# Optimization experiments

Hardware: AMD Instinct MI355X
Metric: run time of the kernel (lower is better)

The kernel has to match this reference:

```python
import math
import jax
import jax.numpy as jnp
from jax import lax

D_MODEL = 1024
BATCH = 4
SEQ = 8192
DEPTH = 2
DEC_BATCH = 32
DEC_SEQ = 4
PAST_LEN = 16384

N_AB_LAYERS = (DEPTH + 1) // 2
N_C_LAYERS = DEPTH // 2
MIX_WIDTH = D_MODEL
POOL_WIDTH = MIX_WIDTH // 2
POOL_WINDOWS = (2, 4, 8, 16)
POOL_GROUP = POOL_WIDTH // len(POOL_WINDOWS)
POOL_STATE = max(POOL_WINDOWS) - 1
SSM_WIDTH = MIX_WIDTH - POOL_WIDTH
SSM_GROUP = 16
SSM_GROUPS = SSM_WIDTH // SSM_GROUP
SSM_STATE = 64
SSM_CHUNK = 128
ATT_HEADS = 16
HEAD_DIM = 64
ATT_WIDTH = ATT_HEADS * HEAD_DIM
DILATED_PATTERNS = ((128, 1), (512, 4), (2048, 16))
MAX_WINDOW = max(w for w, _ in DILATED_PATTERNS)
ATT_BLOCK = 128
FFN_HIDDEN = -(-(8 * D_MODEL) // (3 * 256)) * 256
RMS_EPS = 1e-6


def rms_norm(x, g):
    xf = x.astype(jnp.float32)
    y = xf * lax.rsqrt(jnp.mean(xf * xf, axis=-1, keepdims=True) + RMS_EPS)
    return (y * g.astype(jnp.float32)).astype(x.dtype)


def swiglu_ffn(x, w_gate, w_up, w_down):
    return (jax.nn.silu(x @ w_gate) * (x @ w_up)) @ w_down


def pool_mixer(u, prev, pos, w_grp, scale):
    b, t, c = u.shape
    ext = jnp.concatenate([prev.astype(u.dtype), u], axis=1)
    cs = jnp.pad(jnp.cumsum(ext.astype(jnp.float32), axis=1), ((0, 0), (1, 0), (0, 0)))
    uf = u.astype(jnp.float32)
    lo = POOL_STATE + 1
    groups = []
    for g, w in enumerate(POOL_WINDOWS):
        sl = slice(g * POOL_GROUP, (g + 1) * POOL_GROUP)
        win_sum = cs[:, lo:lo + t, sl] - cs[:, lo - w:lo - w + t, sl]
        count = jnp.minimum(pos + 1, w).astype(jnp.float32)[None, :, None]
        groups.append(win_sum / count - uf[..., sl])
    d = jnp.stack(groups, axis=2)
    y = jnp.einsum('btgc,gce->btge', d, w_grp.astype(jnp.float32)).reshape(b, t, c)
    return y * scale.astype(jnp.float32), ext[:, -POOL_STATE:]


def _linear_recurrence_combine(e1, e2):
    a1, b1 = e1
    a2, b2 = e2
    return a1 * a2, a2 * b1 + b2


def s5_mixer(u, h0, lam_re, lam_im, log_dt, b_re, b_im, c_re, c_im, d_skip):
    b, t, c = u.shape
    f32 = jnp.float32
    lam = lax.complex(lam_re.astype(f32), lam_im.astype(f32))
    dt = jnp.exp(log_dt.astype(f32))[:, None]
    lam_bar = jnp.exp(lam * dt)
    b_mat = lax.complex(b_re.astype(f32), b_im.astype(f32))
    b_bar = ((lam_bar - 1.0) / lam)[..., None] * b_mat
    c_mat = lax.complex(c_re.astype(f32), c_im.astype(f32))
    uf = u.astype(f32)
    chunk = math.gcd(t, SSM_CHUNK)
    u_chunks = jnp.moveaxis(uf.reshape(b, t // chunk, chunk, SSM_GROUPS, SSM_GROUP), 1, 0)

    def step(h, u_c):
        bu = jnp.einsum('gpi,bcgi->bcgp', b_bar, u_c.astype(jnp.complex64))
        bu = bu.at[:, 0].add(lam_bar * h)
        a = jnp.broadcast_to(lam_bar, bu.shape)
        _, hs = lax.associative_scan(_linear_recurrence_combine, (a, bu), axis=1)
        y_c = jnp.einsum('gip,bcgp->bcgi', c_mat, hs).real
        return hs[:, -1], y_c

    h_last, y_chunks = lax.scan(step, h0, u_chunks)
    y = jnp.moveaxis(y_chunks, 0, 1).reshape(b, t, c) + d_skip.astype(f32) * uf
    return y, h_last


def mixer_ab(xn, pool_prev, h0, pos, w_in, pool_w, pool_scale, lam_re, lam_im, log_dt,
             b_re, b_im, c_re, c_im, d_skip, w_glu, b_glu, w_out):
    proj = xn @ w_in
    u_pool, u_ssm = proj[..., :POOL_WIDTH], proj[..., POOL_WIDTH:]
    y_pool, pool_state = pool_mixer(u_pool, pool_prev, pos, pool_w, pool_scale)
    y_ssm, h_last = s5_mixer(u_ssm, h0, lam_re, lam_im, log_dt, b_re, b_im, c_re, c_im, d_skip)
    z = jax.nn.gelu(y_ssm)
    y_ssm = z * jax.nn.sigmoid(z @ w_glu.astype(jnp.float32) + b_glu.astype(jnp.float32))
    y = jnp.concatenate([y_pool, y_ssm], axis=-1).astype(xn.dtype) @ w_out
    return y, pool_state, h_last


def _softmax_stats(sc, valid):
    sc = jnp.where(valid, sc, -jnp.inf)
    m = jnp.max(sc, axis=-1, keepdims=True)
    p = jnp.exp(sc - m)
    l = jnp.sum(p, axis=-1)
    return p, l, m[..., 0] + jnp.log(l)


def _merge_patterns(outs, lses):
    w = jax.nn.softmax(jnp.stack(lses), axis=0)
    return jnp.sum(w[..., None] * jnp.stack(outs), axis=0)


def _to_strided(a, dil):
    b, s = a.shape[:2]
    a = a.reshape((b, s // dil, dil) + a.shape[2:])
    a = jnp.moveaxis(a, 2, 1)
    return a.reshape((b * dil, s // dil) + a.shape[3:])


def _from_strided(a, b, dil):
    n, l = a.shape[:2]
    a = a.reshape((b, dil, l) + a.shape[2:])
    a = jnp.moveaxis(a, 1, 2)
    return a.reshape((b, l * dil) + a.shape[3:])


def _split_qkv(xn, w_qkv):
    b, t, _ = xn.shape
    qkv = (xn @ w_qkv).reshape(b, t, 3, ATT_HEADS, HEAD_DIM)
    return qkv[:, :, 0], qkv[:, :, 1], qkv[:, :, 2]


def dilated_branch_prompt(q, k, v, window, dil):
    b, s, h, e = q.shape
    span = window // dil
    qs, ks, vs = _to_strided(q, dil), _to_strided(k, dil), _to_strided(v, dil)
    l_sub = qs.shape[1]
    nb = -(-l_sub // ATT_BLOCK)
    extra = nb * ATT_BLOCK - l_sub
    qs = jnp.pad(qs, ((0, 0), (0, extra), (0, 0), (0, 0)))
    ks = jnp.pad(ks, ((0, 0), (ATT_BLOCK, extra), (0, 0), (0, 0)))
    vs = jnp.pad(vs, ((0, 0), (ATT_BLOCK, extra), (0, 0), (0, 0)))
    qi = jnp.arange(ATT_BLOCK)[:, None]
    kj = jnp.arange(2 * ATT_BLOCK)[None, :]
    dist = ATT_BLOCK + qi - kj
    band = (dist >= 0) & (dist <= span)
    scale = HEAD_DIM ** -0.5

    def one_block(blk):
        start = blk * ATT_BLOCK
        qb = lax.dynamic_slice_in_dim(qs, start, ATT_BLOCK, axis=1)
        kb = lax.dynamic_slice_in_dim(ks, start, 2 * ATT_BLOCK, axis=1)
        vb = lax.dynamic_slice_in_dim(vs, start, 2 * ATT_BLOCK, axis=1)
        valid = band & (start - ATT_BLOCK + kj >= 0)
        sc = jnp.einsum('nqhe,nkhe->nhqk', qb, kb, preferred_element_type=jnp.float32) * scale
        p, den, lse = _softmax_stats(sc, valid)
        o = jnp.einsum('nhqk,nkhe->nqhe', p, vb.astype(jnp.float32)) / jnp.swapaxes(den, 1, 2)[..., None]
        return o, jnp.swapaxes(lse, 1, 2)

    o_blk, lse_blk = lax.map(one_block, jnp.arange(nb))
    n = qs.shape[0]
    o = jnp.moveaxis(o_blk, 0, 1).reshape(n, nb * ATT_BLOCK, h, e)[:, :l_sub]
    lse = jnp.moveaxis(lse_blk, 0, 1).reshape(n, nb * ATT_BLOCK, h)[:, :l_sub]
    return _from_strided(o, b, dil), _from_strided(lse, b, dil)


def mixer_c_prompt(xn, w_qkv, w_o):
    q, k, v = _split_qkv(xn, w_qkv)
    outs, lses = [], []
    for window, dil in DILATED_PATTERNS:
        o, lse = dilated_branch_prompt(q, k, v, window, dil)
        outs.append(o)
        lses.append(lse)
    b, t = xn.shape[:2]
    y = _merge_patterns(outs, lses).reshape(b, t, ATT_WIDTH).astype(xn.dtype) @ w_o
    keep = min(MAX_WINDOW, t)
    return y, k[:, -keep:], v[:, -keep:]


def mixer_c_sample(xn, cache_k, cache_v, w_qkv, w_o):
    q, k, v = _split_qkv(xn, w_qkv)
    b, t = xn.shape[:2]
    buf = cache_k.shape[1]
    kk = jnp.concatenate([cache_k, k.astype(cache_k.dtype)], axis=1)
    vv = jnp.concatenate([cache_v, v.astype(cache_v.dtype)], axis=1)
    scale = HEAD_DIM ** -0.5
    outs, lses = [], []
    for window, dil in DILATED_PATTERNS:
        span = window // dil
        idx = buf + jnp.arange(t)[:, None] - dil * jnp.arange(span + 1)[None, :]
        valid = idx >= 0
        idx = jnp.maximum(idx, 0)
        kg, vg = kk[:, idx], vv[:, idx]
        sc = jnp.einsum('bthe,btjhe->bhtj', q, kg, preferred_element_type=jnp.float32) * scale
        p, den, lse = _softmax_stats(sc, valid[None, None])
        o = jnp.einsum('bhtj,btjhe->bthe', p, vg.astype(jnp.float32)) / jnp.swapaxes(den, 1, 2)[..., None]
        outs.append(o)
        lses.append(jnp.swapaxes(lse, 1, 2))
    y = _merge_patterns(outs, lses).reshape(b, t, ATT_WIDTH).astype(xn.dtype) @ w_o
    return y, k, v


def setup_inputs(seed: int = 0) -> dict:
    key = jax.random.key(seed)
    ks = jax.random.split(key, 26)
    f32 = jnp.float32

    def nrm(k, shape, scale):
        return jax.random.normal(k, shape, f32) * scale

    buf = min(MAX_WINDOW, PAST_LEN)
    return {
        'x_prompt': nrm(ks[0], (BATCH, SEQ, D_MODEL), 1.0),
        'x_sample': nrm(ks[1], (DEC_BATCH, DEC_SEQ, D_MODEL), 1.0),
        'state_pool': nrm(ks[2], (N_AB_LAYERS, DEC_BATCH, POOL_STATE, POOL_WIDTH), 1.0),
        'state_s5': nrm(ks[3], (N_AB_LAYERS, DEC_BATCH, SSM_GROUPS, SSM_STATE, 2), 0.1),
        'cache_k': nrm(ks[4], (N_C_LAYERS, DEC_BATCH, buf, ATT_HEADS, HEAD_DIM), 1.0),
        'cache_v': nrm(ks[5], (N_C_LAYERS, DEC_BATCH, buf, ATT_HEADS, HEAD_DIM), 1.0),
        'norm_gains': 1.0 + nrm(ks[6], (DEPTH, 4, D_MODEL), 0.1),
        'ab_w_in': nrm(ks[7], (N_AB_LAYERS, D_MODEL, MIX_WIDTH), D_MODEL ** -0.5),
        'ab_pool_w': nrm(ks[8], (N_AB_LAYERS, len(POOL_WINDOWS), POOL_GROUP, POOL_GROUP), POOL_GROUP ** -0.5),
        'ab_pool_scale': 1.0 + nrm(ks[9], (N_AB_LAYERS, POOL_WIDTH), 0.1),
        'ab_lambda_re': -0.5 + nrm(ks[10], (N_AB_LAYERS, SSM_GROUPS, SSM_STATE), 0.01),
        'ab_lambda_im': math.pi * jnp.arange(SSM_STATE, dtype=f32) + nrm(ks[11], (N_AB_LAYERS, SSM_GROUPS, SSM_STATE), 0.01),
        'ab_log_dt': jax.random.uniform(ks[12], (N_AB_LAYERS, SSM_GROUPS), f32, math.log(1e-3), math.log(1e-1)),
        'ab_b_re': nrm(ks[13], (N_AB_LAYERS, SSM_GROUPS, SSM_STATE, SSM_GROUP), (2 * SSM_GROUP) ** -0.5),
        'ab_b_im': nrm(ks[14], (N_AB_LAYERS, SSM_GROUPS, SSM_STATE, SSM_GROUP), (2 * SSM_GROUP) ** -0.5),
        'ab_c_re': nrm(ks[15], (N_AB_LAYERS, SSM_GROUPS, SSM_GROUP, SSM_STATE), SSM_STATE ** -0.5),
        'ab_c_im': nrm(ks[16], (N_AB_LAYERS, SSM_GROUPS, SSM_GROUP, SSM_STATE), SSM_STATE ** -0.5),
        'ab_d': nrm(ks[17], (N_AB_LAYERS, SSM_WIDTH), 1.0),
        'ab_w_glu': nrm(ks[18], (N_AB_LAYERS, SSM_WIDTH, SSM_WIDTH), SSM_WIDTH ** -0.5),
        'ab_b_glu': nrm(ks[19], (N_AB_LAYERS, SSM_WIDTH), 0.01),
        'ab_w_out': nrm(ks[20], (N_AB_LAYERS, MIX_WIDTH, D_MODEL), MIX_WIDTH ** -0.5),
        'c_w_qkv': nrm(ks[21], (N_C_LAYERS, D_MODEL, 3 * ATT_WIDTH), D_MODEL ** -0.5),
# ... rest of the reference not shown
```

## Files before the change

kernel.hip:

```cpp
#include <hip/hip_runtime.h>
#include <hip/hip_cooperative_groups.h>
#include <cstdio>
#include <cstdint>
namespace cg = cooperative_groups;

#define LAS __attribute__((address_space(3)))
#define DI __device__ __forceinline__
typedef unsigned short bf16_t;
typedef short bf16x8 __attribute__((ext_vector_type(8)));
typedef short s16x4 __attribute__((ext_vector_type(4)));
typedef float f32x4 __attribute__((ext_vector_type(4)));
typedef unsigned u32x4 __attribute__((ext_vector_type(4)));
typedef unsigned u32x2 __attribute__((ext_vector_type(2)));
typedef __bf16 bf2_t __attribute__((ext_vector_type(2)));

constexpr int NP = 32768, NS = 128, NT = NP + NS, MT = 33024, DM = 1024, FF = 2816, TP = 8192;
constexpr float EPS = 1e-6f;
constexpr int LDS_BYTES = 131072;
constexpr size_t O_YP = 0, O_YS = 33554432, O_POOLP = 33685504, O_S5P = 33716224, O_KP = 33732608, O_VP = 42121216,
                 O_POOLS = 50509824, O_S5S = 50755584, O_KS = 50886656, O_VS = 51017728;
constexpr size_t MiB = 1u << 20;
constexpr size_t WS_WIN = 0, WS_WOUT = 2 * MiB, WS_WGLU = 4 * MiB, WS_WPOOL = 4 * MiB + 512 * 1024, WS_WO = 5 * MiB, WS_WQKV = 7 * MiB,
                 WS_GU0 = 13 * MiB, WS_GU1 = 24 * MiB, WS_DN0 = 35 * MiB, WS_DN1 = 41 * MiB, WS_BT1 = 47 * MiB, WS_BT2 = 51 * MiB,
                 WS_ROWSS = 57 * MiB, WS_USS = 60 * MiB, WS_LSE = 61 * MiB, WS_XN = 68 * MiB, WS_Y = 133 * MiB, WS_H = 198 * MiB,
                 WS_X = 328 * MiB;
constexpr size_t WS_AP = WS_X, WS_S = WS_X + 48 * MiB, WS_UPOOL = WS_X + 80 * MiB, WS_D = WS_X + 145 * MiB, WS_Z = WS_X + 178 * MiB,
                 WS_YCAT = WS_X + 211 * MiB;
constexpr size_t WS_HACT = WS_X;
constexpr size_t WS_Q = WS_X, WS_K = WS_X + 65 * MiB, WS_V = WS_X + 130 * MiB, WS_OP = WS_X + 195 * MiB, WS_ATT = WS_X + 389 * MiB;
constexpr size_t WS_END = WS_X + 454 * MiB;

struct Params { const float* in[26]; float* out; unsigned char* ws; int ph_lo, ph_hi; };

DI unsigned pk2(float lo, float hi) { bf2_t v; v.x = (__bf16)lo; v.y = (__bf16)hi; return __builtin_bit_cast(unsigned, v); }
DI float bflo(unsigned w) { return __uint_as_float(w << 16); }
DI float bfhi(unsigned w) { return __uint_as_float(w & 0xffff0000u); }
DI float bf2f(bf16_t b) { return __uint_as_float((unsigned)b << 16); }
DI float wave_sum(float v) {
#pragma unroll
    for (int o = 1; o < 64; o <<= 1) v += __shfl_xor(v, o);
    return v;
}
DI float wave_max(float v) {
#pragma unroll
    for (int o = 1; o < 64; o <<= 1) v = fmaxf(v, __shfl_xor(v, o));
    return v;
}
DI float sigmoidf_(float x) { return 1.0f / (1.0f + __expf(-x)); }
DI float gelu_tanh(float y) { const float u = 0.7978845608028654f * (y + 0.044715f * y * y * y); return y / (1.0f + __expf(-2.0f * u)); }
DI void sincos_acc(float a, float& s, float& c) {
    if (fabsf(a) < 0.5f) {
        const float a2 = a * a;
        s = a * (1.f - a2 * (1.f / 6.f) * (1.f - a2 * (1.f / 20.f) * (1.f - a2 * (1.f / 42.f))));
        c = 1.f - a2 * 0.5f * (1.f - a2 * (1.f / 12.f) * (1.f - a2 * (1.f / 30.f) * (1.f - a2 * (1.f / 56.f))));
    } else {
        float r = a * 0.15915494309189535f; r -= floorf(r);
        s = __builtin_amdgcn_sinf(r); c = __builtin_amdgcn_cosf(r);
    }
}
#define LDS_WAIT() asm volatile("s_waitcnt lgkmcnt(0)" ::: "memory")
#define VM_WAIT() asm volatile("s_waitcnt vmcnt(0)" ::: "memory")

constexpr int BM = 256, BK = 64, HALF = 128, NXCD = 8, WGM = 8;
typedef f32x4 Acc[2][2][4][2];
DI int lds_byte(int r, int c) { const int st = (r >> 4) * 2 + (c >> 5), rr = r & 15, cc = c & 31, ob = rr * 64 + cc * 2; return st * 1024 + (ob ^ (((ob >> 9) & 1) << 5)); }
DI void stage_rc(int b, int& R, int& C) { const int st = b / 1024, sb = b % 1024, swz = sb ^ (((sb >> 9) & 1) << 5); R = (st >> 1) * 16 + swz / 64; C = (st & 1) * 32 + (swz % 64) / 2; }

DI bool unit_next(int i, int G, int c, int nM, int nN, int& pm, int& pn) {
    const int nwg = nM * nN; const long L = (long)i * G + c; if (L >= nwg) return false;
    int wgid = (int)L; { const int q = nwg / NXCD, r = nwg % NXCD, xcd = wgid % NXCD, off = wgid / NXCD; wgid = (xcd < r ? xcd * (q + 1) : r * (q + 1) + (xcd - r) * q) + off; }
    const int nig = WGM * nN, gid = wgid / nig, fm = gid * WGM, gsz = (nM - fm) < WGM ? (nM - fm) : WGM;
    pm = fm + ((wgid % nig) % gsz); pn = (wgid % nig) / gsz; return true;
}

template <class Epi>
DI void gemm_tile(LAS unsigned char* lds, const bf16_t* A, int lda, const bf16_t* Bt, int ldb, int K, const Epi& E) {
    const int tid = threadIdx.x, wid = __builtin_amdgcn_readfirstlane(tid >> 6), lane = tid & 63, wr = wid >> 2, wc = wid & 3, fr = lane & 15, fq = lane >> 4;
    unsigned offA[2], offB[2];
#pragma unroll
    for (int i = 0; i < 2; ++i) { int R, C; stage_rc(tid * 16 + i * 8192, R, C); offA[i] = (unsigned)(R * lda + C) * 2u; offB[i] = (unsigned)(R * ldb + C) * 2u; }
    const unsigned ldsw = (unsigned)wid * 1024u;
    const size_t hA = (size_t)HALF * lda * 2, hB = (size_t)HALF * ldb * 2;
    const char* cA = (const char*)A; const char* cB = (const char*)Bt;
    const int aoff = lds_byte(wr * 64 + fr, fq * 8), boff = lds_byte(wc * 32 + fr, fq * 8);
#define SA(b, h) (((b) * 2 + (h)) * 16384)
#define SB(b, h) ((4 + (b) * 2 + (h)) * 16384)
#define STG(bufoff, gbase, voff) do { _Pragma("unroll") for (int _i = 0; _i < 2; ++_i) { unsigned _vo = (voff)[_i]; asm volatile("" : "+v"(_vo)); \
        __builtin_amdgcn_global_load_lds((const unsigned*)((gbase) + _vo), (LAS unsigned*)(lds + (bufoff) + ldsw + _i * 8192), 16, 0, 0); } } while (0)
#define STA(b, h, kt) STG(SA(b, h), cA + (h) * hA + (size_t)(kt) * 128, offA)
#define STB(b, h, kt) STG(SB(b, h), cB + (h) * hB + (size_t)(kt) * 128, offB)
#define LDA(dst, b, h) do { _Pragma("unroll") for (int m = 0; m < 4; ++m) _Pragma("unroll") for (int k = 0; k < 2; ++k) dst[m][k] = *(const LAS bf16x8*)(lds + SA(b, h) + aoff + m * 2048 + k * 1024); } while (0)
#define LDB(dst, b, h) do { _Pragma("unroll") for (int n = 0; n < 2; ++n) _Pragma("unroll") for (int k = 0; k < 2; ++k) dst[n][k] = *(const LAS bf16x8*)(lds + SB(b, h) + boff + n * 2048 + k * 1024); } while (0)
#define MMA(ai, bj, Af, Bf) do { __builtin_amdgcn_s_setprio(1); _Pragma("unroll") for (int m = 0; m < 4; ++m) _Pragma("unroll") for (int n = 0; n < 2; ++n) _Pragma("unroll") for (int k = 0; k < 2; ++k) \
        acc[ai][bj][m][n] = __builtin_amdgcn_mfma_f32_16x16x32_bf16(Bf[n][k], Af[m][k], acc[ai][bj][m][n], 0, 0, 0); __builtin_amdgcn_s_setprio(0); } while (0)
#define WAIT_V(n) asm volatile("s_waitcnt vmcnt(" #n ")" ::: "memory")
#define WAIT_L(n) asm volatile("s_waitcnt lgkmcnt(" #n ")" ::: "memory")
#define BAR __builtin_amdgcn_s_barrier()
#define SCHED __builtin_amdgcn_sched_barrier(0)
    Acc acc;
#pragma unroll
    for (int a = 0; a < 2; ++a)
#pragma unroll
        for (int b = 0; b < 2; ++b)
#pragma unroll
            for (int m = 0; m < 4; ++m)
#pragma unroll
                for (int n = 0; n < 2; ++n) acc[a][b][m][n] = (f32x4){0.f, 0.f, 0.f, 0.f};
    bf16x8 At[4][2], B0[2][2], B1[2][2];
    const int nt = K / BK;
    STB(0, 0, 0); STA(0, 0, 0); STB(0, 1, 0); STA(0, 1, 0);
    if (wr == 1) BAR;
    WAIT_V(4); BAR;
    STB(1, 0, 1); STA(1, 0, 1); STB(1, 1, 1);
    WAIT_V(6); BAR;
    for (int t = 0; t < nt - 2; t += 2) {
        LDB(B0, 0, 0); SCHED; LDA(At, 0, 0); STA(1, 1, t + 1);
        WAIT_L(8); BAR; WAIT_L(0); MMA(0, 0, At, B0); BAR; SCHED;
        LDB(B1, 0, 1); STB(0, 0, t + 2);
        BAR; WAIT_L(0); MMA(0, 1, At, B1); BAR;
        LDA(At, 0, 1); STA(0, 0, t + 2);
        BAR; WAIT_L(0); MMA(1, 0, At, B0); BAR; SCHED;
        STB(0, 1, t + 2);
        WAIT_V(6); BAR; MMA(1, 1, At, B1); BAR;
        LDB(B0, 1, 0); SCHED; LDA(At, 1, 0); STA(0, 1, t + 2);
        WAIT_L(8); BAR; WAIT_L(0); MMA(0, 0, At, B0); BAR; SCHED;
        LDB(B1, 1, 1); STB(1, 0, t + 3);
        BAR; WAIT_L(0); MMA(0, 1, At, B1); BAR;
        LDA(At, 1, 1); STA(1, 0, t + 3);
        BAR; WAIT_L(0); MMA(1, 0, At, B0); BAR; SCHED;
        STB(1, 1, t + 3);
        WAIT_V(6); BAR; MMA(1, 1, At, B1); BAR;
    }
    { LDB(B0, 0, 0); LDA(At, 0, 0); STA(1, 1, nt - 1);
      BAR; WAIT_L(0); MMA(0, 0, At, B0); BAR;
      LDB(B1, 0, 1); BAR; WAIT_L(0); MMA(0, 1, At, B1); BAR;
      LDA(At, 0, 1); WAIT_V(4); BAR; WAIT_L(0); MMA(1, 0, At, B0); MMA(1, 1, At, B1); BAR; }
    { LDB(B0, 1, 0); LDA(At, 1, 0); WAIT_V(2); BAR; WAIT_L(0); MMA(0, 0, At, B0); BAR;
      LDB(B1, 1, 1); WAIT_V(0); BAR; WAIT_L(0); MMA(0, 1, At, B1); BAR;
      LDA(At, 1, 1); BAR; WAIT_L(0); MMA(1, 0, At, B0); MMA(1, 1, At, B1); BAR; }
    if (wr == 0) BAR;
    E(acc, wr, wc, fr, fq);
    VM_WAIT();
#undef SA
#undef SB
#undef STG
#undef STA
#undef STB
#undef LDA
#undef LDB
#undef MMA
#undef WAIT_V
#undef WAIT_L
#undef BAR
#undef SCHED
}

#define EPI_ROWS(...) _Pragma("unroll") for (int ai = 0; ai < 2; ++ai) _Pragma("unroll") for (int m = 0; m < 4; ++m) { const int rr = ai * 128 + wr * 64 + m * 16 + fr; __VA_ARGS__ asm volatile("" ::: "memory"); }
#define EPI_COLS(...) _Pragma("unroll") for (int bj = 0; bj < 2; ++bj) _Pragma("unroll") for (int n = 0; n < 2; ++n) { const int cc = bj * 128 + wc * 32 + n * 16 + 4 * fq; const f32x4 v = acc[ai][bj][m][n]; __VA_ARGS__ }

struct EpiProj {
    float* upool; bf16_t* Ap; float* uss; int row0, col0;
    DI void operator()(const Acc& acc, int wr, int wc, int fr, int fq) const {
        if (col0 < 512) {
            EPI_ROWS(const size_t row = row0 + rr; EPI_COLS(*(f32x4*)(upool + row * 512 + col0 + cc) = v;))
        } else {
            EPI_ROWS(const int row = row0 + rr;
                EPI_COLS(const int c2 = col0 - 512 + cc; const int g = c2 >> 4, i = c2 & 15;
                    if (row < NP) { u32x2 w; w.x = pk2(v[0], v[1]); w.y = pk2(v[2], v[3]);
                        *(u32x2*)(Ap + ((size_t)g * 2048 + (row >> 4)) * 384 + 128 + (row & 15) * 16 + i) = w; }
                    else if (row < NT) { *(f32x4*)(uss + (size_t)(row - NP) * 512 + c2) = v; }))
        }
    }
};
// ... 217 lines not shown
            for (int qb = 0; qb < NQ; ++qb) { f32x4 a = (f32x4){0.f, 0.f, 0.f, 0.f};
                a = __builtin_amdgcn_mfma_f32_16x16x32_bf16(kf[kbl][0], qf[qb][0], a, 0, 0, 0);
                a = __builtin_amdgcn_mfma_f32_16x16x32_bf16(kf[kbl][1], qf[qb][1], a, 0, 0, 0); st[kbl][qb] = a; }
        bf16x8 pf[NQ];
#pragma unroll
        for (int qb = 0; qb < NQ; ++qb) {
            const int lq = l0 + 16 * qb + i; float mx = -INFINITY;
#pragma unroll
            for (int kbl = 0; kbl < 2; ++kbl)
#pragma unroll
                for (int r = 0; r < 4; ++r) { const int lk = kbase + 16 * kbl + 4 * g + r; const bool ok = (lk >= 0) && (lk <= lq) && (lq - lk <= 128);
                    const float s = ok ? st[kbl][qb][r] : -INFINITY; st[kbl][qb][r] = s; mx = fmaxf(mx, s); }
            mx = fmaxf(mx, __shfl_xor(mx, 16)); mx = fmaxf(mx, __shfl_xor(mx, 32));
            const float mn = fmaxf(mrun[qb], mx); const float alpha = __expf(mrun[qb] - mn); mrun[qb] = mn;
            float ps = 0.f;
#pragma unroll
            for (int kbl = 0; kbl < 2; ++kbl)
#pragma unroll
                for (int r = 0; r < 4; ++r) { const float pv = __expf(st[kbl][qb][r] - mn); st[kbl][qb][r] = pv; ps += pv; }
            lsum[qb] = lsum[qb] * alpha + ps;
#pragma unroll
            for (int db = 0; db < 4; ++db) o[qb][db] = o[qb][db] * alpha;
            u32x4 pw; pw.x = pk2(st[0][qb][0], st[0][qb][1]); pw.y = pk2(st[0][qb][2], st[0][qb][3]); pw.z = pk2(st[1][qb][0], st[1][qb][1]); pw.w = pk2(st[1][qb][2], st[1][qb][3]);
            pf[qb] = __builtin_bit_cast(bf16x8, pw);
        }
        s16x4 lo[4], hi[4];
        asm volatile("s_waitcnt vmcnt(0) lgkmcnt(0)\n\t"
                     "ds_read_b64_tr_b16 %0, %8\n\tds_read_b64_tr_b16 %1, %8 offset:32\n\tds_read_b64_tr_b16 %2, %8 offset:64\n\tds_read_b64_tr_b16 %3, %8 offset:96\n\t"
                     "ds_read_b64_tr_b16 %4, %8 offset:2304\n\tds_read_b64_tr_b16 %5, %8 offset:2336\n\tds_read_b64_tr_b16 %6, %8 offset:2368\n\tds_read_b64_tr_b16 %7, %8 offset:2400\n\t"
                     "s_waitcnt lgkmcnt(0)"
                     : "=&v"(lo[0]), "=&v"(lo[1]), "=&v"(lo[2]), "=&v"(lo[3]), "=&v"(hi[0]), "=&v"(hi[1]), "=&v"(hi[2]), "=&v"(hi[3]) : "v"(traddr) : "memory");
#pragma unroll
        for (int db = 0; db < 4; ++db) { const bf16x8 vf = __builtin_shufflevector(lo[db], hi[db], 0, 1, 2, 3, 4, 5, 6, 7);
#pragma unroll
            for (int qb = 0; qb < NQ; ++qb) o[qb][db] = __builtin_amdgcn_mfma_f32_16x16x32_bf16(vf, pf[qb], o[qb][db], 0, 0, 0); }
    }
#pragma unroll
    for (int qb = 0; qb < NQ; ++qb) {
        float l = lsum[qb]; l += __shfl_xor(l, 16); l += __shfl_xor(l, 32);
        const float inv = 1.f / l; const size_t row = (size_t)pat * MT + rowbase + (size_t)dil * (l0 + 16 * qb + i);
#pragma unroll
        for (int db = 0; db < 4; ++db) { const f32x4 v = o[qb][db] * inv; u32x2 w; w.x = pk2(v[0], v[1]); w.y = pk2(v[2], v[3]); *(u32x2*)(Op + row * 1024 + h * 64 + 16 * db + 4 * g) = w; }
        if (g == 0) lse[row * 16 + h] = mrun[qb] + __logf(l);
    }
}

DI void attn_sample_unit(const Params& p, int u, const bf16_t* Q, const bf16_t* Kb, const bf16_t* Vb, bf16_t* att, LAS float* sl, int lane) {
    const int h = u & 15, t = (u >> 4) & 3, b = u >> 6;
    const size_t qrow = (size_t)NP + b * 4 + t;
    const float* ck = p.in[4]; const float* cv = p.in[5];
    sl[lane] = bf2f(Q[qrow * 1024 + h * 64 + lane]);
    LDS_WAIT();
    float mx = -INFINITY;
#pragma unroll 1
    for (int e = 0; e < 9; ++e) { const int pat = e / 3, r = e - 3 * pat; const int dil = 1 << (2 * pat);
        const int j = lane + 64 * r; const bool valid = j <= 128; const int idx = 2048 + t - dil * (valid ? j : 0);
        float dot = 0.f;
        if (idx >= 2048) { const bf16_t* kp = Kb + ((size_t)NP + b * 4 + (idx - 2048)) * 1024 + h * 64;
#pragma unroll 8
            for (int d = 0; d < 64; ++d) dot += sl[d] * bf2f(kp[d]); }
        else { const float* kp = ck + (((size_t)b * 2048 + idx) * 16 + h) * 64;
#pragma unroll
            for (int d4 = 0; d4 < 16; ++d4) { const f32x4 kv = *(const f32x4*)(kp + 4 * d4); const f32x4 qv = *(const LAS f32x4*)(sl + 4 * d4); dot += (kv[0] * qv[0] + kv[1] * qv[1]) + (kv[2] * qv[2] + kv[3] * qv[3]); } }
        if (valid) { sl[64 + pat * 192 + j] = dot; mx = fmaxf(mx, dot); } }
    mx = wave_max(mx);
    LDS_WAIT();
    float ls = 0.f;
#pragma unroll 1
    for (int e = 0; e < 9; ++e) { const int pat = e / 3, r = e - 3 * pat; const int j = lane + 64 * r;
        if (j <= 128) { const float pv = __expf(sl[64 + pat * 192 + j] - mx); sl[64 + pat * 192 + j] = pv; ls += pv; } }
    ls = wave_sum(ls);
    LDS_WAIT();
    float acc = 0.f;
#pragma unroll
    for (int pat = 0; pat < 3; ++pat) { const int dil = 1 << (2 * pat);
#pragma unroll 8
        for (int j = 0; j <= 128; ++j) { const int idx = 2048 + t - dil * j; const float pv = sl[64 + pat * 192 + j];
            const float vv = idx >= 2048 ? bf2f(Vb[((size_t)NP + b * 4 + (idx - 2048)) * 1024 + h * 64 + lane]) : cv[(((size_t)b * 2048 + idx) * 16 + h) * 64 + lane];
            acc += pv * vv; } }
    att[qrow * 1024 + h * 64 + lane] = (bf16_t)(pk2(acc / ls, 0.f) & 0xffffu);
    LDS_WAIT();
}


#define w_in_t ((bf16_t*)(ws + WS_WIN))
#define w_out_t ((bf16_t*)(ws + WS_WOUT))
#define w_glu_t ((bf16_t*)(ws + WS_WGLU))
#define w_pool_t ((bf16_t*)(ws + WS_WPOOL))
#define w_o_t ((bf16_t*)(ws + WS_WO))
#define w_qkv_t ((bf16_t*)(ws + WS_WQKV))
#define Bt1 ((bf16_t*)(ws + WS_BT1))
#define Bt2 ((bf16_t*)(ws + WS_BT2))
#define rowss ((float*)(ws + WS_ROWSS))
#define uss ((float*)(ws + WS_USS))
#define lse ((float*)(ws + WS_LSE))
#define xn ((bf16_t*)(ws + WS_XN))
#define ybuf ((bf16_t*)(ws + WS_Y))
#define hbuf ((float*)(ws + WS_H))
#define Ap ((bf16_t*)(ws + WS_AP))
#define Sbuf ((float*)(ws + WS_S))
#define upool ((float*)(ws + WS_UPOOL))
#define dbuf ((bf16_t*)(ws + WS_D))
#define zbuf ((bf16_t*)(ws + WS_Z))
#define ycat ((bf16_t*)(ws + WS_YCAT))
#define hact ((bf16_t*)(ws + WS_HACT))
#define Qb ((bf16_t*)(ws + WS_Q))
#define Kb ((bf16_t*)(ws + WS_K))
#define Vb ((bf16_t*)(ws + WS_V))
#define Op ((bf16_t*)(ws + WS_OP))
#define att ((bf16_t*)(ws + WS_ATT))
#define gains (p.in[6])
#ifndef PHMASK
#define PHMASK 0xFFFFFFFFu
#endif
#define PHASE_BEGIN(k) if (((PHMASK >> (k)) & 1u) && p.ph_lo <= (k) && (k) < p.ph_hi) {
#define PHASE_END(k) } if (p.ph_lo <= (k) && (k) + 1 < p.ph_hi) grid.sync();

template <int layer>
DI void layer_tail(const Params& p, LAS unsigned char* lds, cg::grid_group& grid, const int bx, const int G, const int gw, const int NGW, const int lane) {
    unsigned char* ws = p.ws;
    constexpr int pb = 6 + layer * 8;
    const float* gl = gains + (size_t)layer * 4 * DM;
        PHASE_BEGIN(pb)
        { const bf16_t* A = layer == 0 ? ycat : att; const bf16_t* W = layer == 0 ? w_out_t : w_o_t;
          int pm, pn; for (int i = 0; unit_next(i, G, bx, 129, 4, pm, pn); ++i) {
            EpiY E{ybuf, rowss, pm * 256, pn * 256};
            gemm_tile(lds, A + (size_t)pm * 256 * DM, DM, W + (size_t)pn * 256 * DM, DM, DM, E); } }
        PHASE_END(pb)
        PHASE_BEGIN(pb + 1)
        { for (int r = gw; r < NT; r += NGW) { const float* hin = layer == 0 ? in_row(p, r) : hbuf + (size_t)r * DM;
            res_row(hin, ybuf + (size_t)r * DM, rowss + (size_t)r * 16, gl + DM, gl + 2 * DM, hbuf + (size_t)r * DM, xn + (size_t)r * DM, lane); } }
        PHASE_END(pb + 1)
        PHASE_BEGIN(pb + 2)
        { const bf16_t* W = (const bf16_t*)(ws + (layer ? WS_GU1 : WS_GU0));
          int pm, pn; for (int i = 0; unit_next(i, G, bx, 129, 22, pm, pn); ++i) {
            EpiGU E{hact, pm * 256, pn};
            gemm_tile(lds, xn + (size_t)pm * 256 * DM, DM, W + (size_t)pn * 256 * DM, DM, DM, E); } }
        PHASE_END(pb + 2)
        PHASE_BEGIN(pb + 3)
        { const bf16_t* W = (const bf16_t*)(ws + (layer ? WS_DN1 : WS_DN0));
          int pm, pn; for (int i = 0; unit_next(i, G, bx, 129, 4, pm, pn); ++i) {
            EpiY E{ybuf, rowss, pm * 256, pn * 256};
            gemm_tile(lds, hact + (size_t)pm * 256 * FF, FF, W + (size_t)pn * 256 * FF, FF, FF, E); } }
        PHASE_END(pb + 3)
        PHASE_BEGIN(pb + 4)
        { for (int r = gw; r < NT; r += NGW) {
            float* hout = layer == 0 ? hbuf + (size_t)r * DM : (r < NP ? p.out + O_YP + (size_t)r * DM : p.out + O_YS + (size_t)(r - NP) * DM);
            res_row(hbuf + (size_t)r * DM, ybuf + (size_t)r * DM, rowss + (size_t)r * 16, gl + 3 * DM, gains + 4 * DM, hout, layer == 0 ? xn + (size_t)r * DM : nullptr, lane); } }
        PHASE_END(pb + 4)
    }

__global__ void __launch_bounds__(512, 2) mega(Params p) {
    extern __shared__ __attribute__((aligned(16))) unsigned char lds_raw[];
    LAS unsigned char* lds = (LAS unsigned char*)lds_raw;
    cg::grid_group grid = cg::this_grid();
    const int tid = threadIdx.x, lane = tid & 63, wave = __builtin_amdgcn_readfirstlane(tid >> 6);
    const int G = gridDim.x, bx = blockIdx.x;
    const int gw = bx * 8 + wave, NGW = G * 8;
    const int gt = bx * 512 + tid, NGT = G * 512;
    unsigned char* ws = p.ws;

    PHASE_BEGIN(0)
    {
        if (bx < 32) { s5_tables(p, bx, lds, Bt1 + (size_t)bx * 65536, Bt2 + (size_t)bx * 98304); }
        LAS float* scr = (LAS float*)(lds + wave * 16384);
        constexpr int I_IN = 512, I_OUT = 512, I_GLU = 128, I_POOL = 32, I_O = 512, I_QKV = 1536, I_G = 1408, I_D = 1408;
        constexpr int NITEMS = I_IN + I_OUT + I_GLU + I_POOL + I_O + I_QKV + 4 * I_G + 2 * I_D;
        for (int it = gw; it < NITEMS; it += NGW) {
            int r = it;
            if (r < I_IN) { tr_plain(p.in[7], 1024, 1024, w_in_t, r, scr, lane); continue; } r -= I_IN;
            if (r < I_OUT) { tr_plain(p.in[20], 1024, 1024, w_out_t, r, scr, lane); continue; } r -= I_OUT;
            if (r < I_GLU) { tr_plain(p.in[18], 512, 512, w_glu_t, r, scr, lane); continue; } r -= I_GLU;
            if (r < I_POOL) { const int gg = r >> 3, q = r & 7, kb = q >> 2, nb = q & 3;
                transpose_item(p.in[8] + (size_t)gg * 16384, 128, 64 * kb, 32 * nb, w_pool_t, 256, gg * 128 + 32 * nb, (gg & 1) * 128 + 64 * kb, scr, lane); continue; } r -= I_POOL;
            if (r < I_O) { tr_plain(p.in[22], 1024, 1024, w_o_t, r, scr, lane); continue; } r -= I_O;
            if (r < I_QKV) { tr_plain(p.in[21], 1024, 3072, w_qkv_t, r, scr, lane); continue; } r -= I_QKV;
            if (r < 4 * I_G) { const int which = r / I_G, q = r % I_G; const int layer = which >> 1, up = which & 1;
                const float* W = p.in[up ? 24 : 23] + (size_t)layer * 1024 * FF; bf16_t* WT = (bf16_t*)(ws + (layer ? WS_GU1 : WS_GU0));
                const int nblk = FF / 32, kb = q / nblk, nb = q % nblk, n0 = 32 * nb;
                transpose_item(W, FF, 64 * kb, n0, WT, 1024, (n0 >> 7) * 256 + up * 128 + (n0 & 127), 64 * kb, scr, lane); continue; } r -= 4 * I_G;
            { const int layer = r / I_D, q = r % I_D; tr_plain(p.in[25] + (size_t)layer * FF * 1024, FF, 1024, (bf16_t*)(ws + (layer ? WS_DN1 : WS_DN0)), q, scr, lane); }
        }
        for (int it = gt; it < 512 * 16; it += NGT) { const int n = it >> 4, c8 = it & 15; const int gg = n >> 7;
            *(u32x4*)(w_pool_t + (size_t)n * 256 + ((gg & 1) ^ 1) * 128 + c8 * 8) = (u32x4){0u, 0u, 0u, 0u}; }
        for (int r = gw; r < MT; r += NGW) {
            if (r < NT) norm_row(in_row(p, r), gains, xn + (size_t)r * DM, lane);
            else { for (int j = 0; j < 4; ++j) *(u32x2*)(xn + (size_t)r * DM + 4 * lane + 256 * j) = (u32x2){0u, 0u}; }
        }
    }
    PHASE_END(0)

    PHASE_BEGIN(1)
    { int pm, pn; for (int i = 0; unit_next(i, G, bx, 129, 4, pm, pn); ++i) {
        EpiProj E{upool, Ap, uss, pm * 256, pn * 256};
        gemm_tile(lds, xn + (size_t)pm * 256 * DM, DM, w_in_t + (size_t)pn * 256 * DM, DM, DM, E); } }
    PHASE_END(1)

    PHASE_BEGIN(2)
    {
        for (int L = bx; L < 256; L += G) { const int g = L >> 3, mt = L & 7;
            EpiS1 E{Sbuf, g, mt * 256};
            gemm_tile(lds, Ap + ((size_t)g * 2048 + mt * 256) * 384 + 128, 384, Bt1 + (size_t)g * 65536, 256, 256, E); }
        for (int u = gw; u < 1024; u += NGW) s5_sample_unit(p, u, uss, zbuf, lane);
        for (int it = gt; it < (NP / 16) * 128; it += NGT) { const int cq = it & 127, run = it >> 7; const int c = cq * 4, gi = c >> 7, w = 2 << gi;
            const int t0 = run * 16, tb0 = t0 & (TP - 1); const float* up = upool + (size_t)t0 * 512 + c;
            f32x4 sum = (f32x4){0.f, 0.f, 0.f, 0.f};
            for (int s = 1; s < w; ++s) if (tb0 - s >= 0) sum += *(const f32x4*)(up - (size_t)s * 512);
            for (int k = 0; k < 16; ++k) { const f32x4 uv = *(const f32x4*)(up + (size_t)k * 512); sum += uv; const int tb = tb0 + k; const int cnt = tb + 1 < w ? tb + 1 : w;
                const f32x4 dv = sum * (1.0f / (float)cnt) - uv; u32x2 o; o.x = pk2(dv[0], dv[1]); o.y = pk2(dv[2], dv[3]); *(u32x2*)(dbuf + (size_t)(t0 + k) * 512 + c) = o;
                if (tb - w + 1 >= 0) sum -= *(const f32x4*)(up + (size_t)(k - w + 1) * 512);
                if (tb >= TP - 15) *(f32x4*)(p.out + O_POOLP + ((size_t)(t0 >> 13) * 15 + (tb - (TP - 15))) * 512 + c) = uv; } }
        for (int it = gt; it < 32 * 128; it += NGT) { const int cq = it & 127, b = it >> 7; const int c = cq * 4, gi = c >> 7, w = 2 << gi;
            const float* sp = p.in[2] + (size_t)b * 15 * 512 + c; const float* up = upool + (size_t)(NP + b * 4) * 512 + c;
            for (int t = 0; t < 4; ++t) { f32x4 sum = (f32x4){0.f, 0.f, 0.f, 0.f};
                for (int s = 0; s < w; ++s) { const int e = 15 + t - s; sum += e >= 15 ? *(const f32x4*)(up + (size_t)(e - 15) * 512) : *(const f32x4*)(sp + (size_t)e * 512); }
                const f32x4 uv = *(const f32x4*)(up + (size_t)t * 512); const f32x4 dv = sum * (1.0f / (float)w) - uv;
                u32x2 o; o.x = pk2(dv[0], dv[1]); o.y = pk2(dv[2], dv[3]); *(u32x2*)(dbuf + (size_t)(NP + b * 4 + t) * 512 + c) = o; }
            for (int r = 0; r < 15; ++r) { const f32x4 v = r < 11 ? *(const f32x4*)(sp + (size_t)(r + 4) * 512) : *(const f32x4*)(up + (size_t)(r - 11) * 512);
                *(f32x4*)(p.out + O_POOLS + ((size_t)b * 15 + r) * 512 + c) = v; } }
    }
    PHASE_END(2)

    PHASE_BEGIN(3)
    {
        if (wave == 0 && bx < 128) { const int b = bx >> 5, g = bx & 31;
            const float dt = __expf(p.in[12][g]); const float zr = p.in[10][g * 64 + lane] * dt * 16.f, zi = p.in[11][g * 64 + lane] * dt * 16.f;
            float s, c; sincos_acc(zi, s, c); const float mag = __expf(zr); const float c_r = mag * c, c_i = mag * s;
            const float* Sp = Sbuf + ((size_t)g * 2048 + b * 512) * 128 + lane; bf16_t* Hp = Ap + ((size_t)g * 2048 + b * 512) * 384 + lane;
            float hr = 0.f, hi = 0.f;
            for (int c0 = 0; c0 < 512; c0 += 16) { float sr[16], si[16];
#pragma unroll
                for (int k = 0; k < 16; ++k) { sr[k] = Sp[(size_t)(c0 + k) * 128]; si[k] = Sp[(size_t)(c0 + k) * 128 + 64]; }
#pragma unroll
                for (int k = 0; k < 16; ++k) { const unsigned w = pk2(hr, hi); Hp[(size_t)(c0 + k) * 384] = (bf16_t)(w & 0xffffu); Hp[(size_t)(c0 + k) * 384 + 64] = (bf16_t)(w >> 16);
                    const float n_r = c_r * hr - c_i * hi + sr[k], n_i = c_r * hi + c_i * hr + si[k]; hr = n_r; hi = n_i; } }
            float* o = p.out + O_S5P + (((size_t)b * 32 + g) * 64 + lane) * 2; o[0] = hr; o[1] = hi;
        }
        __syncthreads();
        int pm, pn; for (int i = 0; unit_next(i, G, bx, 129, 2, pm, pn); ++i) {
            EpiPool E{ycat, p.in[9], pm * 256, pn * 256};
            gemm_tile(lds, dbuf + (size_t)pm * 256 * 512 + pn * 256, 512, w_pool_t + (size_t)pn * 256 * 256, 256, 256, E); }
    }
    PHASE_END(3)

    PHASE_BEGIN(4)
    { for (int L = bx; L < 256; L += G) { const int g = L >> 3, mt = L & 7;
        EpiS2 E{zbuf, Ap, p.in[17], g, mt * 256};
        gemm_tile(lds, Ap + ((size_t)g * 2048 + mt * 256) * 384, 384, Bt2 + (size_t)g * 98304, 384, 384, E); } }
    PHASE_END(4)

    PHASE_BEGIN(5)
    { int pm, pn; for (int i = 0; unit_next(i, G, bx, 129, 2, pm, pn); ++i) {
        EpiGlu E{ycat, zbuf, p.in[19], pm * 256, pn * 256};
        gemm_tile(lds, zbuf + (size_t)pm * 256 * 512, 512, w_glu_t + (size_t)pn * 256 * 512, 512, 512, E); } }
    PHASE_END(5)

    layer_tail<0>(p, lds, grid, bx, G, gw, NGW, lane);
            PHASE_BEGIN(11)
            { int pm, pn; for (int i = 0; unit_next(i, G, bx, 129, 12, pm, pn); ++i) {
                EpiQKV E{Qb, p.out, pm * 256, pn * 256};
                gemm_tile(lds, xn + (size_t)pm * 256 * DM, DM, w_qkv_t + (size_t)pn * 256 * DM, DM, DM, E); } }
            PHASE_END(11)
            PHASE_BEGIN(12)
            {
                for (int u = gw; u < 2048; u += NGW) attn_sample_unit(p, u, Qb, Kb, Vb, att, (LAS float*)(lds + wave * 8192), lane);
                for (int u = gw; u < 3 * 16384; u += NGW) attn_prompt_unit(u, Qb, Kb, Vb, Op, lse, lds + wave * 8192, lane);
            }
            PHASE_END(12)
            PHASE_BEGIN(13)
            { for (int it = gt; it < NP * 128; it += NGT) { const int c8 = it & 127, row = it >> 7, h = c8 >> 3;
                const float l0 = lse[(size_t)row * 16 + h], l1 = lse[((size_t)MT + row) * 16 + h], l2 = lse[((size_t)2 * MT + row) * 16 + h];
                const float mx = fmaxf(l0, fmaxf(l1, l2)); float w0 = __expf(l0 - mx), w1 = __expf(l1 - mx), w2 = __expf(l2 - mx); const float inv = 1.f / (w0 + w1 + w2); w0 *= inv; w1 *= inv; w2 *= inv;
                const u32x4 a = *(const u32x4*)(Op + (size_t)row * 1024 + c8 * 8), b = *(const u32x4*)(Op + ((size_t)MT + row) * 1024 + c8 * 8), c = *(const u32x4*)(Op + ((size_t)2 * MT + row) * 1024 + c8 * 8);
                u32x4 o;
                o.x = pk2(w0 * bflo(a.x) + w1 * bflo(b.x) + w2 * bflo(c.x), w0 * bfhi(a.x) + w1 * bfhi(b.x) + w2 * bfhi(c.x));
                o.y = pk2(w0 * bflo(a.y) + w1 * bflo(b.y) + w2 * bflo(c.y), w0 * bfhi(a.y) + w1 * bfhi(b.y) + w2 * bfhi(c.y));
                o.z = pk2(w0 * bflo(a.z) + w1 * bflo(b.z) + w2 * bflo(c.z), w0 * bfhi(a.z) + w1 * bfhi(b.z) + w2 * bfhi(c.z));
                o.w = pk2(w0 * bflo(a.w) + w1 * bflo(b.w) + w2 * bflo(c.w), w0 * bfhi(a.w) + w1 * bfhi(b.w) + w2 * bfhi(c.w));
                *(u32x4*)(att + (size_t)row * 1024 + c8 * 8) = o; } }
            PHASE_END(13)
            layer_tail<1>(p, lds, grid, bx, G, gw, NGW, lane);
}

constexpr int NPHASES = 19;

extern "C" void kernel_launch(void* const* d_in, const int* in_sizes, int n_in, void* d_out, int out_size, void* d_ws, size_t ws_size, hipStream_t stream) {
    static int grid = 0;
    if (grid == 0) {
        int dev = 0, cus = 0, per_cu = 0;
        hipGetDevice(&dev);
        hipDeviceGetAttribute(&cus, hipDeviceAttributeMultiprocessorCount, dev);
        hipFuncSetAttribute((const void*)mega, hipFuncAttributeMaxDynamicSharedMemorySize, LDS_BYTES);
        hipOccupancyMaxActiveBlocksPerMultiprocessor(&per_cu, (const void*)mega, 512, LDS_BYTES);
        if (per_cu < 1) per_cu = 1;
        grid = cus * 1;
        if (ws_size < WS_END) fprintf(stderr, "kernel_launch: workspace too small: %zu < %zu\n", ws_size, (size_t)WS_END);
        fprintf(stderr, "kernel_launch: cus %d per_cu %d grid %d n_in %d out %d ws %zu\n", cus, per_cu, grid, n_in, out_size, ws_size);
    }
    Params p{};
    for (int i = 0; i < 26; ++i) p.in[i] = (const float*)d_in[i];
    p.out = (float*)d_out; p.ws = (unsigned char*)d_ws; p.ph_lo = 0; p.ph_hi = NPHASES;
    void* args[] = {&p};
    hipError_t e = hipLaunchCooperativeKernel((const void*)mega, dim3(grid), dim3(512), args, LDS_BYTES, stream);
    if (e != hipSuccess) fprintf(stderr, "cooperative launch failed: %s (grid %d)\n", hipGetErrorString(e), grid);
}
```

Measured before the change: 3.395 ms.

## Replace cooperative grid.sync with hierarchical per-XCD atomic barrier between phases

Adds a two-level software grid barrier. Blocks first arrive on a counter for their XCD, and only the last arriver per XCD touches a global top-level counter before releasing its XCD through a generation word. After the first phase this replaces every cooperative grid.sync, aiming to cut cross-die atomic traffic and barrier latency in the persistent megakernel. The GEMM staging address math also moves to 32-bit scalar offsets added to the per-lane offset. Risks are correctness of the fence and generation logic, a spin timeout that silently breaks out, and extra LDS used for the barrier state.

```diff
diff --git a/kernel.hip b/kernel.hip
--- a/kernel.hip
+++ b/kernel.hip
@@ -16,7 +16,7 @@
 
 constexpr int NP = 32768, NS = 128, NT = NP + NS, MT = 33024, DM = 1024, FF = 2816, TP = 8192;
 constexpr float EPS = 1e-6f;
-constexpr int LDS_BYTES = 131072;
+constexpr int LDS_BYTES = 131072 + 256;
 constexpr size_t O_YP = 0, O_YS = 33554432, O_POOLP = 33685504, O_S5P = 33716224, O_KP = 33732608, O_VP = 42121216,
                  O_POOLS = 50509824, O_S5S = 50755584, O_KS = 50886656, O_VS = 51017728;
 constexpr size_t MiB = 1u << 20;
@@ -29,6 +29,7 @@
 constexpr size_t WS_HACT = WS_X;
 constexpr size_t WS_Q = WS_X, WS_K = WS_X + 65 * MiB, WS_V = WS_X + 130 * MiB, WS_OP = WS_X + 195 * MiB, WS_ATT = WS_X + 389 * MiB;
 constexpr size_t WS_END = WS_X + 454 * MiB;
+constexpr size_t WS_CTL = 60 * MiB + 512 * 1024;
 
 struct Params { const float* in[26]; float* out; unsigned char* ws; int ph_lo, ph_hi; };
 
@@ -80,15 +81,15 @@
 #pragma unroll
     for (int i = 0; i < 2; ++i) { int R, C; stage_rc(tid * 16 + i * 8192, R, C); offA[i] = (unsigned)(R * lda + C) * 2u; offB[i] = (unsigned)(R * ldb + C) * 2u; }
     const unsigned ldsw = (unsigned)wid * 1024u;
-    const size_t hA = (size_t)HALF * lda * 2, hB = (size_t)HALF * ldb * 2;
+    const unsigned hA = (unsigned)(HALF * lda * 2), hB = (unsigned)(HALF * ldb * 2);
     const char* cA = (const char*)A; const char* cB = (const char*)Bt;
     const int aoff = lds_byte(wr * 64 + fr, fq * 8), boff = lds_byte(wc * 32 + fr, fq * 8);
 #define SA(b, h) (((b) * 2 + (h)) * 16384)
 #define SB(b, h) ((4 + (b) * 2 + (h)) * 16384)
-#define STG(bufoff, gbase, voff) do { _Pragma("unroll") for (int _i = 0; _i < 2; ++_i) { unsigned _vo = (voff)[_i]; asm volatile("" : "+v"(_vo)); \
+#define STG(bufoff, gbase, soff, voff) do { _Pragma("unroll") for (int _i = 0; _i < 2; ++_i) { unsigned _vo = (voff)[_i]; asm volatile("" : "+v"(_vo)); _vo += (unsigned)(soff); \
         __builtin_amdgcn_global_load_lds((const unsigned*)((gbase) + _vo), (LAS unsigned*)(lds + (bufoff) + ldsw + _i * 8192), 16, 0, 0); } } while (0)
-#define STA(b, h, kt) STG(SA(b, h), cA + (h) * hA + (size_t)(kt) * 128, offA)
-#define STB(b, h, kt) STG(SB(b, h), cB + (h) * hB + (size_t)(kt) * 128, offB)
+#define STA(b, h, kt) STG(SA(b, h), cA, (h) * hA + (unsigned)(kt) * 128u, offA)
+#define STB(b, h, kt) STG(SB(b, h), cB, (h) * hB + (unsigned)(kt) * 128u, offB)
 #define LDA(dst, b, h) do { _Pragma("unroll") for (int m = 0; m < 4; ++m) _Pragma("unroll") for (int k = 0; k < 2; ++k) dst[m][k] = *(const LAS bf16x8*)(lds + SA(b, h) + aoff + m * 2048 + k * 1024); } while (0)
 #define LDB(dst, b, h) do { _Pragma("unroll") for (int n = 0; n < 2; ++n) _Pragma("unroll") for (int k = 0; k < 2; ++k) dst[n][k] = *(const LAS bf16x8*)(lds + SB(b, h) + boff + n * 2048 + k * 1024); } while (0)
 #define MMA(ai, bj, Af, Bf) do { __builtin_amdgcn_s_setprio(1); _Pragma("unroll") for (int m = 0; m < 4; ++m) _Pragma("unroll") for (int n = 0; n < 2; ++n) _Pragma("unroll") for (int k = 0; k < 2; ++k) \
@@ -472,6 +473,67 @@
     LDS_WAIT();
 }
 
+
+#define XB_TMO      128
+#define XB_XCNT(j)  (256  + 64 * (j))
+#define XB_XSUB(j)  (1280 + 64 * (j))
+#define XB_XGEN(j)  (2304 + 64 * (j))
+#define XB_TOP      3328
+#define XB_TOPGEN   3392
+#define XCD_BAR_WORDS 3456
+#define XB_SPIN_CAP (1u << 22)
+DI unsigned xb_ld(unsigned* p)              { return __hip_atomic_load(p, __ATOMIC_RELAXED, __HIP_MEMORY_SCOPE_AGENT); }
+DI unsigned xb_add(unsigned* p, unsigned v) { return __hip_atomic_fetch_add(p, v, __ATOMIC_RELAXED, __HIP_MEMORY_SCOPE_AGENT); }
+DI unsigned xb_xcc_id() { return (unsigned)__builtin_amdgcn_s_getreg((3 << 11) | 20) & 0xFu; }
+#define XB_SPIN(cond, bar) do { unsigned _sp = 0; while (cond) { __builtin_amdgcn_s_sleep(1); \
+    if ((++_sp & 255u) == 0u) { if (xb_ld(&(bar)[XB_TMO])) break; if (_sp > XB_SPIN_CAP) { atomicAdd(&(bar)[XB_TMO], 1u); break; } } } } while (0)
+struct XcdBarrier { unsigned* bar; unsigned x; volatile LAS unsigned* st; };
+DI XcdBarrier xcd_barrier_post(unsigned* bar, volatile LAS unsigned* st) {
+    XcdBarrier b; b.bar = bar; b.x = xb_xcc_id(); b.st = st;
+    if (threadIdx.x == 0) (void)xb_add(&bar[XB_XCNT(b.x)], 1u);
+    return b;
+}
+DI void xcd_barrier_complete(unsigned* bar, unsigned x, unsigned& nloc, unsigned& nx) {
+    const unsigned G = gridDim.x * gridDim.y * gridDim.z;
+    unsigned sum, cnt, mine, sp = 0u;
+    for (;;) {
+        sum = 0u; cnt = 0u; mine = 0u;
+#pragma unroll
+        for (unsigned j = 0; j < 16; ++j) { const unsigned c = xb_ld(&bar[XB_XCNT(j)]); sum += c; cnt += (c > 0u) ? 1u : 0u; mine = (j == x) ? c : mine; }
+        if (sum == G) break;
+        __builtin_amdgcn_s_sleep(1);
+        if ((++sp & 255u) == 0u) { if (xb_ld(&bar[XB_TMO])) break; if (sp > XB_SPIN_CAP) { atomicAdd(&bar[XB_TMO], 1u); break; } }
+    }
+    nloc = mine > 0u ? mine : 1u; nx = cnt > 0u ? cnt : 1u;
+}
+DI void xcd_barrier(const XcdBarrier& b) {
+    asm volatile("s_waitcnt vmcnt(0)" ::: "memory");
+    __syncthreads();
+    if (threadIdx.x == 0) {
+        unsigned* bar = b.bar;
+        __builtin_amdgcn_s_waitcnt(0);
+        unsigned nloc = b.st[0], nx = b.st[1];
+        if (nloc == 0u) { xcd_barrier_complete(bar, b.x, nloc, nx); b.st[0] = nloc; b.st[1] = nx; }
+        const unsigned old = xb_add(&bar[XB_XSUB(b.x)], 1u);
+        const unsigned gen = old / nloc;
+        if (old + 1u == (gen + 1u) * nloc) {
+            __builtin_amdgcn_fence(__ATOMIC_RELEASE, "agent");
+            asm volatile("s_waitcnt vmcnt(0)" ::: "memory");
+            const unsigned og = xb_add(&bar[XB_TOP], 1u);
+            const unsigned tg = og / nx;
+            if (og + 1u == (tg + 1u) * nx) xb_add(&bar[XB_TOPGEN], 1u);
+            else XB_SPIN(xb_ld(&bar[XB_TOPGEN]) == tg, bar);
+            __builtin_amdgcn_fence(__ATOMIC_ACQUIRE, "agent");
+            xb_add(&bar[XB_XGEN(b.x)], 1u);
+            asm volatile("s_waitcnt vmcnt(0)" ::: "memory");
+        } else {
+            XB_SPIN(xb_ld(&bar[XB_XGEN(b.x)]) == gen, bar);
+            __builtin_amdgcn_fence(__ATOMIC_ACQUIRE, "agent");
+            asm volatile("s_waitcnt vmcnt(0)" ::: "memory");
+        }
+    }
+    __syncthreads();
+}
 
 #define w_in_t ((bf16_t*)(ws + WS_WIN))
 #define w_out_t ((bf16_t*)(ws + WS_WOUT))
@@ -503,11 +565,14 @@
 #ifndef PHMASK
 #define PHMASK 0xFFFFFFFFu
 #endif
-#define PHASE_BEGIN(k) if (((PHMASK >> (k)) & 1u) && p.ph_lo <= (k) && (k) < p.ph_hi) {
-#define PHASE_END(k) } if (p.ph_lo <= (k) && (k) + 1 < p.ph_hi) grid.sync();
+#ifndef DUPMASK
+#define DUPMASK 0u
+#endif
+#define PHASE_BEGIN(k) if (((PHMASK >> (k)) & 1u) && p.ph_lo <= (k) && (k) < p.ph_hi) { for (int _rep = 0; _rep < 1 + (int)((DUPMASK >> (k)) & 1u); ++_rep) { if (_rep) __syncthreads();
+#define PHASE_END(k) } } if (p.ph_lo <= (k) && (k) + 1 < p.ph_hi) { if ((k) == 0) { grid.sync(); xbar = xcd_barrier_post((unsigned*)(p.ws + WS_CTL), (volatile LAS unsigned*)(lds + 131072)); } else xcd_barrier(xbar); }
 
 template <int layer>
-DI void layer_tail(const Params& p, LAS unsigned char* lds, cg::grid_group& grid, const int bx, const int G, const int gw, const int NGW, const int lane) {
+DI void layer_tail(const Params& p, LAS unsigned char* lds, cg::grid_group& grid, XcdBarrier& xbar, const int bx, const int G, const int gw, const int NGW, const int lane) {
     unsigned char* ws = p.ws;
     constexpr int pb = 6 + layer * 8;
     const float* gl = gains + (size_t)layer * 4 * DM;
@@ -549,6 +614,10 @@
     const int gw = bx * 8 + wave, NGW = G * 8;
     const int gt = bx * 512 + tid, NGT = G * 512;
     unsigned char* ws = p.ws;
+    XcdBarrier xbar; xbar.bar = (unsigned*)(ws + WS_CTL); xbar.x = 0; xbar.st = (volatile LAS unsigned*)(lds + 131072);
+    if (tid < 64) ((LAS unsigned*)(lds + 131072))[tid] = 0u;
+    if (bx == 0) { for (int i = tid; i < 4096; i += 512) ((unsigned*)(ws + WS_CTL))[i] = 0u; }
+    __syncthreads();
 
     PHASE_BEGIN(0)
     {
@@ -645,7 +714,7 @@
         gemm_tile(lds, zbuf + (size_t)pm * 256 * 512, 512, w_glu_t + (size_t)pn * 256 * 512, 512, 512, E); } }
     PHASE_END(5)
 
-    layer_tail<0>(p, lds, grid, bx, G, gw, NGW, lane);
+    layer_tail<0>(p, lds, grid, xbar, bx, G, gw, NGW, lane);
             PHASE_BEGIN(11)
             { int pm, pn; for (int i = 0; unit_next(i, G, bx, 129, 12, pm, pn); ++i) {
                 EpiQKV E{Qb, p.out, pm * 256, pn * 256};
@@ -669,7 +738,7 @@
                 o.w = pk2(w0 * bflo(a.w) + w1 * bflo(b.w) + w2 * bflo(c.w), w0 * bfhi(a.w) + w1 * bfhi(b.w) + w2 * bfhi(c.w));
                 *(u32x4*)(att + (size_t)row * 1024 + c8 * 8) = o; } }
             PHASE_END(13)
-            layer_tail<1>(p, lds, grid, bx, G, gw, NGW, lane);
+            layer_tail<1>(p, lds, grid, xbar, bx, G, gw, NGW, lane);
 }
 
 constexpr int NPHASES = 19;
```

After: 3.007 ms. 11.4% less time.
